# Performance work log

Measured on AMD Instinct MI355X. Metric: run time of the kernel, lower is better.

## Reference

```python
"""Two-layer hybrid decoder trunk with parallel head groups (Hymba-style) and adaLN conditioning.

Each layer:
  mixer sub-layer : h = RMSNorm(x)*(1+scale)+shift ; p = h @ W_in (one combined projection whose
                    columns are partitioned among three head groups)
                    A: chunked causal spatial gating unit (gMLP), 4 heads x 64
                    B: Griffin recurrent block (causal conv4 + RG-LRU), 6 blocks x 64
                    C: RWKV-7 time mixing (data-dependent decay, generalized delta-rule state), 6 heads x 64
                    y = concat(A,B,C) @ W_out ; x = x + gate * y
  channel sub-layer: h = RMSNorm(x)*(1+scale)+shift ; x = x + gate * ConvGLU-FFN(h)
Final RMSNorm.
Inputs : x (BATCH, SEQ, D_MODEL) f32, c (BATCH, D_MODEL) f32, per-layer weights stacked on a DEPTH axis.
Output : (BATCH, SEQ, D_MODEL).
"""
import jax, jax.numpy as jnp
from jax import lax

D_MODEL = 1024
BATCH = 8
SEQ = 4096
DEPTH = 2

HEAD_DIM = 64
D_A = D_MODEL // 4
D_B = 3 * D_MODEL // 8
D_C = 3 * D_MODEL // 8
D_MIX = D_A + D_B + D_C
N_HEADS_A = D_A // HEAD_DIM
N_BLOCKS_B = D_B // HEAD_DIM
N_HEADS_C = D_C // HEAD_DIM
CHUNK = 128
CONV_B = 4
LRU_C = 8.0
LORA_W = 64
LORA_A = 64
LORA_G = 128
D_FF = 2816
CONV_FF = 3
N_MOD = 6
EPS = 1e-6
LN_EPS = 1e-5
GN_EPS = 64e-5
P_A = 2 * D_A
P_B = 2 * D_B
P_C = 3 * D_C + LORA_W + LORA_A + LORA_G
P_IN = P_A + P_B + P_C


def rms_norm(x, g):
    xf = x.astype(jnp.float32)
    y = xf * lax.rsqrt(jnp.mean(xf * xf, axis=-1, keepdims=True) + EPS)
    return (y * g.astype(jnp.float32)).astype(x.dtype)


def causal_dwconv(x, w, b):
    k_w = w.shape[0]
    s = x.shape[1]
    xp = jnp.pad(x, ((0, 0), (k_w - 1, 0), (0, 0)))
    y = b + w[0] * xp[:, 0:s]
    for j in range(1, k_w):
        y = y + w[j] * xp[:, j:j + s]
    return y


def token_shift(x):
    return jnp.pad(x[:, :-1], ((0, 0), (1, 0), (0, 0)))


def chunked_sgu(p, ln_g, ln_b, w_s, b_s):
    z = jax.nn.gelu(p)
    u, v = jnp.split(z, 2, axis=-1)
    vf = v.astype(jnp.float32)
    mu = jnp.mean(vf, axis=-1, keepdims=True)
    var = jnp.mean(jnp.square(vf - mu), axis=-1, keepdims=True)
    v = ((vf - mu) * lax.rsqrt(var + LN_EPS) * ln_g.astype(jnp.float32) + ln_b.astype(jnp.float32)).astype(p.dtype)
    bn, s, _ = v.shape
    v = v.reshape(bn, s // CHUNK, CHUNK, N_HEADS_A, HEAD_DIM)
    mask = jnp.tril(jnp.ones((CHUNK, CHUNK), dtype=bool))
    w = jnp.where(mask, w_s, 0.0)
    mixed = jnp.einsum('hts,bnshd->bnthd', w, v) + b_s.T[None, None, :, :, None]
    return u * mixed.reshape(bn, s, D_A)


def rg_lru_block(p, conv_w, conv_b, w_ra, b_ra, w_ix, b_ix, lam):
    xr, yg = jnp.split(p, 2, axis=-1)
    xr = causal_dwconv(xr, conv_w, conv_b)
    bn, s, _ = xr.shape
    xh = xr.reshape(bn, s, N_BLOCKS_B, HEAD_DIM)
    r = jax.nn.sigmoid(jnp.einsum('bshi,hij->bshj', xh, w_ra).reshape(bn, s, D_B) + b_ra)
    i = jax.nn.sigmoid(jnp.einsum('bshi,hij->bshj', xh, w_ix).reshape(bn, s, D_B) + b_ix)
    log_a = (-LRU_C * r.astype(jnp.float32)) * jax.nn.softplus(-lam.astype(jnp.float32))
    a = jnp.exp(log_a)
    bterm = jnp.sqrt(-jnp.expm1(2.0 * log_a)) * (i * xr).astype(jnp.float32)

    def combine(left, right):
        a1, b1 = left
        a2, b2 = right
        return a1 * a2, a2 * b1 + b2

    _, h = lax.associative_scan(combine, (a, bterm), axis=1)
    return jax.nn.gelu(yg) * h.astype(p.dtype)


def rwkv7_time_mix(p, mu, w0, w2, a0, a2, g2, k_k, k_a, r_k, ln_w, ln_b):
    p = p + (token_shift(p) - p) * mu
    r, k, v, xw, xa, xg = jnp.split(
        p, [D_C, 2 * D_C, 3 * D_C, 3 * D_C + LORA_W, 3 * D_C + LORA_W + LORA_A], axis=-1)
    w = -jax.nn.softplus(-(w0 + jnp.tanh(xw) @ w2)) - 0.5
    decay = jnp.exp(-jnp.exp(w.astype(jnp.float32)))
    a = jax.nn.sigmoid(a0 + xa @ a2)
    g = jax.nn.sigmoid(xg) @ g2
    bn, s, _ = r.shape

    def heads(t):
        return t.astype(jnp.float32).reshape(bn, s, N_HEADS_C, HEAD_DIM)

    kk = heads(k * k_k)
    kk = kk * lax.rsqrt(jnp.maximum(jnp.sum(kk * kk, axis=-1, keepdims=True), 1e-24))
    k = k * (1.0 + (a - 1.0) * k_a)
    rh, kh, vh, wh, ah = heads(r), heads(k), heads(v), heads(decay), heads(a)

    def step(state, inp):
        r_t, w_t, k_t, v_t, kk_t, a_t = inp
        sa = jnp.einsum('bhvk,bhk->bhv', state, kk_t)
        state = (state * w_t[:, :, None, :]
                 - sa[..., :, None] * (kk_t * a_t)[..., None, :]
                 + v_t[..., :, None] * k_t[..., None, :])
        return state, jnp.einsum('bhvk,bhk->bhv', state, r_t)

    seq_first = [jnp.moveaxis(t, 1, 0) for t in (rh, wh, kh, vh, kk, ah)]
    state0 = jnp.zeros((bn, N_HEADS_C, HEAD_DIM, HEAD_DIM), jnp.float32)
    _, out = lax.scan(step, state0, tuple(seq_first))
    out = jnp.moveaxis(out, 0, 1)
    mean = jnp.mean(out, axis=-1, keepdims=True)
    var = jnp.mean(jnp.square(out - mean), axis=-1, keepdims=True)
    out = ((out - mean) * lax.rsqrt(var + GN_EPS) * ln_w.astype(jnp.float32).reshape(N_HEADS_C, HEAD_DIM)
           + ln_b.astype(jnp.float32).reshape(N_HEADS_C, HEAD_DIM))
    bonus = jnp.sum(rh * kh * r_k.astype(jnp.float32), axis=-1, keepdims=True) * vh
    out = (out + bonus).reshape(bn, s, D_C).astype(p.dtype)
    return out * g


def conv_glu_ffn(h, w_up, conv_w, conv_b, w_down):
    gate, val = jnp.split(h @ w_up, 2, axis=-1)
    gate = causal_dwconv(gate, conv_w, conv_b)
    return (jax.nn.silu(gate) * val) @ w_down


def setup_inputs(seed: int = 0) -> dict:
    key = jax.random.key(seed)
    ks = jax.random.split(key, 40)
    f32 = jnp.float32
    nrm = lambda k, shape, s: jax.random.normal(k, shape, f32) * s
    L = DEPTH
    u_a = jax.random.uniform(ks[15], (L, D_B), f32, 0.9, 0.999)
    s_a = u_a ** (1.0 / LRU_C)
    return {
        "x": nrm(ks[0], (BATCH, SEQ, D_MODEL), 1.0),
        "c": nrm(ks[1], (BATCH, D_MODEL), 1.0),
        "w_mod": nrm(ks[2], (L, D_MODEL, N_MOD * D_MODEL), 0.5 * D_MODEL ** -0.5),
        "b_mod": nrm(ks[3], (L, N_MOD * D_MODEL), 0.02),
        "norm_mix": 1.0 + nrm(ks[4], (L, D_MODEL), 0.02),
        "w_in": nrm(ks[5], (L, D_MODEL, P_IN), D_MODEL ** -0.5),
        "w_out": nrm(ks[6], (L, D_MIX, D_MODEL), D_MIX ** -0.5),
        "sgu_ln_g": 1.0 + nrm(ks[7], (L, D_A), 0.02),
        "sgu_ln_b": nrm(ks[8], (L, D_A), 0.02),
        "sgu_w": nrm(ks[9], (L, N_HEADS_A, CHUNK, CHUNK), 0.05),
        "sgu_b": 1.0 + nrm(ks[10], (L, N_HEADS_A, CHUNK), 0.02),
        "lru_conv_w": nrm(ks[11], (L, CONV_B, D_B), CONV_B ** -0.5),
        "lru_conv_b": nrm(ks[12], (L, D_B), 0.02),
        "lru_w_a": nrm(ks[13], (L, N_BLOCKS_B, HEAD_DIM, HEAD_DIM), HEAD_DIM ** -0.5),
        "lru_b_a": nrm(ks[14], (L, D_B), 0.02),
        "lru_w_x": nrm(ks[16], (L, N_BLOCKS_B, HEAD_DIM, HEAD_DIM), HEAD_DIM ** -0.5),
        "lru_b_x": nrm(ks[17], (L, D_B), 0.02),
        "lru_lambda": jnp.log(s_a) - jnp.log1p(-s_a),
        "rwkv_mu": jax.random.uniform(ks[18], (L, P_C), f32, 0.0, 1.0),
        "rwkv_w0": jax.random.uniform(ks[19], (L, D_C), f32, -6.0, -1.0),
        "rwkv_w2": nrm(ks[20], (L, LORA_W, D_C), 0.5 * LORA_W ** -0.5),
        "rwkv_a0": nrm(ks[21], (L, D_C), 0.1),
        "rwkv_a2": nrm(ks[22], (L, LORA_A, D_C), 0.5 * LORA_A ** -0.5),
        "rwkv_g2": nrm(ks[23], (L, LORA_G, D_C), LORA_G ** -0.5),
        "rwkv_k_k": 0.85 + nrm(ks[24], (L, D_C), 0.02),
        "rwkv_k_a": 1.0 + nrm(ks[25], (L, D_C), 0.02),
        "rwkv_r_k": nrm(ks[26], (L, N_HEADS_C, HEAD_DIM), 0.1),
        "rwkv_ln_w": 1.0 + nrm(ks[27], (L, D_C), 0.02),
        "rwkv_ln_b": nrm(ks[28], (L, D_C), 0.02),
        "norm_ffn": 1.0 + nrm(ks[29], (L, D_MODEL), 0.02),
        "ffn_w_up": nrm(ks[30], (L, D_MODEL, 2 * D_FF), D_MODEL ** -0.5),
        "ffn_conv_w": nrm(ks[31], (L, CONV_FF, D_FF), CONV_FF ** -0.5),
        "ffn_conv_b": nrm(ks[32], (L, D_FF), 0.02),
        "ffn_w_down": nrm(ks[33], (L, D_FF, D_MODEL), D_FF ** -0.5),
        "norm_final": 1.0 + nrm(ks[34], (D_MODEL,), 0.02),
    }


def reference(x, c, w_mod, b_mod, norm_mix, w_in, w_out,
              sgu_ln_g, sgu_ln_b, sgu_w, sgu_b,
              lru_conv_w, lru_conv_b, lru_w_a, lru_b_a, lru_w_x, lru_b_x, lru_lambda,
              rwkv_mu, rwkv_w0, rwkv_w2, rwkv_a0, rwkv_a2, rwkv_g2, rwkv_k_k, rwkv_k_a,
              rwkv_r_k, rwkv_ln_w, rwkv_ln_b,
              norm_ffn, ffn_w_up, ffn_conv_w, ffn_conv_b, ffn_w_down, norm_final):
    c_act = jax.nn.silu(c)
    for l in range(DEPTH):
        mod = c_act @ w_mod[l] + b_mod[l]
        sh1, sc1, gt1, sh2, sc2, gt2 = [m[:, None, :] for m in jnp.split(mod, N_MOD, axis=-1)]
        h = rms_norm(x, norm_mix[l]) * (1.0 + sc1) + sh1
        p = h @ w_in[l]
        p_a, p_b, p_c = jnp.split(p, [P_A, P_A + P_B], axis=-1)
        y_a = chunked_sgu(p_a, sgu_ln_g[l], sgu_ln_b[l], sgu_w[l], sgu_b[l])
        y_b = rg_lru_block(p_b, lru_conv_w[l], lru_conv_b[l], lru_w_a[l], lru_b_a[l],
                           lru_w_x[l], lru_b_x[l], lru_lambda[l])
        y_c = rwkv7_time_mix(p_c, rwkv_mu[l], rwkv_w0[l], rwkv_w2[l], rwkv_a0[l], rwkv_a2[l],
                             rwkv_g2[l], rwkv_k_k[l], rwkv_k_a[l], rwkv_r_k[l],
                             rwkv_ln_w[l], rwkv_ln_b[l])
        y = jnp.concatenate([y_a, y_b, y_c], axis=-1) @ w_out[l]
        x = x + gt1 * y
        h = rms_norm(x, norm_ffn[l]) * (1.0 + sc2) + sh2
        x = x + gt2 * conv_glu_ffn(h, ffn_w_up[l], ffn_conv_w[l], ffn_conv_b[l], ffn_w_down[l])
    return rms_norm(x, norm_final)
```

## Files before the change

kernel.hip:

```cpp
#include <hip/hip_runtime.h>
#include <hip/hip_cooperative_groups.h>
#include <cstdio>
#include <cstdint>
namespace pg8 {
#define PG8_LAS __attribute__((address_space(3)))
typedef unsigned short bf16_t;
typedef short bf16x8 __attribute__((ext_vector_type(8)));
typedef float f32x4 __attribute__((ext_vector_type(4)));
typedef unsigned u32x4 __attribute__((ext_vector_type(4)));
constexpr int BM = 256, BK = 64, HALF = 128, HTB = HALF * BK * 2  , STAGE_BYTES = 8 * HTB, NXCD = 8, WGM = 8;

__host__ __device__ __forceinline__ int lds_byte(int r, int c) { const int st = (r >> 4) * 2 + (c >> 5), rr = r & 15, cc = c & 31, ob = rr * 64 + cc * 2; return st * 1024 + (ob ^ (((ob >> 9) & 1) << 5)); }
__host__ __device__ __forceinline__ void stage_rc(int b, int& R, int& C) { const int st = b / 1024, sb = b % 1024, swz = sb ^ (((sb >> 9) & 1) << 5); R = (st >> 1) * 16 + swz / 64; C = (st & 1) * 32 + (swz % 64) / 2; }
__host__ __device__ __forceinline__ int perm32(int rho) { const int n = rho >> 4, i = rho & 15; return 8 * (i >> 2) + 4 * n + (i & 3); }

struct Unit { int pm, pn; };
struct Gemm { const bf16_t* A; const bf16_t* Bt; int M, N, K; };

struct StaticOrder {
    int nM, nN, nwg, G, c;
    __host__ __device__ void init(int M, int N, int G_, int c_) { nM = M / BM; nN = N / BM; nwg = nM * nN; G = G_; c = c_; }
    __host__ __device__ bool next(int i, Unit& u) const {
        const long L = (long)i * G + c; if (L >= nwg) return false;
        int wgid = (int)L; { const int q = nwg / NXCD, r = nwg % NXCD, xcd = wgid % NXCD, off = wgid / NXCD; wgid = (xcd < r ? xcd * (q + 1) : r * (q + 1) + (xcd - r) * q) + off; }
// ... 29 lines not shown
#pragma unroll
            for (int n = 0; n < 2; ++n) bv[bj][n] = bias ? *(const f32x4*)(bias + bcol0 + bj * HALF + 4 * n) : (f32x4){0.f, 0.f, 0.f, 0.f};
#pragma unroll
        for (int ai = 0; ai < 2; ++ai)
#pragma unroll
            for (int m = 0; m < 4; ++m) { bf16_t* rowp = base + (size_t)(row0 + ai * HALF + m * 16) * ldc + col0;
#pragma unroll
                for (int bj = 0; bj < 2; ++bj) { f32x4 v0 = acc[ai][bj][m][0] + bv[bj][0], v1 = acc[ai][bj][m][1] + bv[bj][1];
                    if (ACT == 1) { f32x2 a = gelu_pk((f32x2){v0[0], v0[1]}), b = gelu_pk((f32x2){v0[2], v0[3]}), c = gelu_pk((f32x2){v1[0], v1[1]}), d = gelu_pk((f32x2){v1[2], v1[3]});
                        v0 = (f32x4){a.x, a.y, b.x, b.y}; v1 = (f32x4){c.x, c.y, d.x, d.y}; }
                    v0 = v0 * sc; v1 = v1 * sc; u32x4 w; w.x = cvt_pk_bf16(v0[0], v0[1]); w.y = cvt_pk_bf16(v0[2], v0[3]); w.z = cvt_pk_bf16(v1[0], v1[1]); w.w = cvt_pk_bf16(v1[2], v1[3]);
                    *(u32x4*)(rowp + bj * HALF) = w; } }
    }
};

struct EpiRes {
    static constexpr bool PERM = false, AFTER_DRAIN = false;
    const float* base; float* out; int ldc; const float* gate; int gate_ld; int rows_per_batch;
    __device__ __forceinline__ void operator()(const f32x4 (&acc)[2][2][4][2], const Unit& u, int wr, int wc, int fr, int fq) const {
        const int row0 = u.pm * BM + wr * 64 + fr, col0 = u.pn * BM + wc * 32 + 4 * fq;
        const float* gp = gate + (size_t)((u.pm * BM) / rows_per_batch) * gate_ld + col0;
        f32x4 gv[2][2];
#pragma unroll
        for (int bj = 0; bj < 2; ++bj)
#pragma unroll
            for (int n = 0; n < 2; ++n) gv[bj][n] = *(const f32x4*)(gp + bj * HALF + n * 16);
        f32x4 pre[3][2][2];
#define ER_LOAD(slot, g_) do { const size_t off_ = (size_t)(row0 + ((g_) >> 2) * HALF + ((g_) & 3) * 16) * ldc + col0; _Pragma("unroll") for (int bj = 0; bj < 2; ++bj) _Pragma("unroll") for (int n = 0; n < 2; ++n) pre[slot][bj][n] = *(const f32x4*)(base + off_ + bj * HALF + n * 16); } while (0)
        ER_LOAD(0, 0); ER_LOAD(1, 1);
#pragma unroll
// ... 10 lines not shown
    static constexpr bool PERM = true, AFTER_DRAIN = false;
    bf16_t* G; bf16_t* V; int ldc;
    __device__ __forceinline__ void operator()(const f32x4 (&acc)[2][2][4][2], const Unit& u, int wr, int wc, int fr, int fq) const {
        const int row0 = u.pm * BM + wr * 64 + fr, col0 = u.pn * HALF + wc * 32 + 8 * fq;
#pragma unroll
        for (int ai = 0; ai < 2; ++ai)
#pragma unroll
            for (int m = 0; m < 4; ++m) { const size_t off = (size_t)(row0 + ai * HALF + m * 16) * ldc + col0;
#pragma unroll
                for (int bj = 0; bj < 2; ++bj) { const f32x4 v0 = acc[ai][bj][m][0], v1 = acc[ai][bj][m][1];
                    u32x4 w; w.x = cvt_pk_bf16(v0[0], v0[1]); w.y = cvt_pk_bf16(v0[2], v0[3]); w.z = cvt_pk_bf16(v1[0], v1[1]); w.w = cvt_pk_bf16(v1[2], v1[3]);
                    *(u32x4*)((bj ? V : G) + off) = w; } }
    }
};

template <int CTRL> __device__ __forceinline__ float dpp_keep(float old, float src) {
    return __builtin_bit_cast(float, __builtin_amdgcn_update_dpp(__builtin_bit_cast(int, old), __builtin_bit_cast(int, src), CTRL, 0xf, 0xf, false)); }
template <int CTRL> __device__ __forceinline__ float dpp_mov(float src) { return __builtin_bit_cast(float, __builtin_amdgcn_mov_dpp(__builtin_bit_cast(int, src), CTRL, 0xf, 0xf, true)); }
struct EpiGLU {
    static constexpr bool PERM = true, AFTER_DRAIN = false;
    bf16_t* H; int ldc; const float* cw; const float* cb; float* TG; float* HG; float* HV; PG8_LAS float* tail;
    __device__ __forceinline__ void operator()(const f32x4 (&acc)[2][2][4][2], const Unit& u, int wr, int wc, int fr, int fq) const {
        const int row0 = u.pm * BM + wr * 64 + fr, cl = wc * 32 + 8 * fq, col0 = u.pn * HALF + cl;
        if (fr >= 14) {
#pragma unroll
            for (int ai = 0; ai < 2; ++ai)
#pragma unroll
                for (int n = 0; n < 2; ++n) *(PG8_LAS f32x4*)(tail + ((ai * 2 + wr) * 2 + (fr - 14)) * 128 + cl + 4 * n) = acc[ai][0][3][n];
            if (wr == 1) {
#pragma unroll
                for (int n = 0; n < 2; ++n) *(f32x4*)(TG + ((size_t)u.pm * 2 + (fr - 14)) * ldc + col0 + 4 * n) = acc[1][0][3][n];
            }
        }
        if (wr == 0 && fr < 2) {
#pragma unroll
            for (int n = 0; n < 2; ++n) { *(f32x4*)(HG + ((size_t)u.pm * 2 + fr) * ldc + col0 + 4 * n) = acc[0][0][0][n]; *(f32x4*)(HV + ((size_t)u.pm * 2 + fr) * ldc + col0 + 4 * n) = acc[0][1][0][n]; }
        }
        f32x4 w0[2], w1[2], w2[2], b0[2];
#pragma unroll
        for (int n = 0; n < 2; ++n) { w0[n] = *(const f32x4*)(cw + col0 + 4 * n); w1[n] = *(const f32x4*)(cw + ldc + col0 + 4 * n); w2[n] = *(const f32x4*)(cw + 2 * ldc + col0 + 4 * n); b0[n] = *(const f32x4*)(cb + col0 + 4 * n); }
        asm volatile("s_waitcnt lgkmcnt(0)" ::: "memory"); __builtin_amdgcn_s_barrier(); asm volatile("" ::: "memory");
#pragma unroll
        for (int ai = 0; ai < 2; ++ai) {
            f32x4 t0[2], t1[2];
            const bool have = (wr == 1) || (ai == 1);
            const int sa = (wr == 1) ? ai : 0, sw = (wr == 1) ? 0 : 1;
#pragma unroll
            for (int n = 0; n < 2; ++n) {
                t0[n] = have ? *(const PG8_LAS f32x4*)(tail + ((sa * 2 + sw) * 2 + 0) * 128 + cl + 4 * n) : (f32x4){0.f, 0.f, 0.f, 0.f};
                t1[n] = have ? *(const PG8_LAS f32x4*)(tail + ((sa * 2 + sw) * 2 + 1) * 128 + cl + 4 * n) : (f32x4){0.f, 0.f, 0.f, 0.f}; }
#pragma unroll
            for (int m = 0; m < 4; ++m) {
                u32x4 wout;
#pragma unroll
                for (int n = 0; n < 2; ++n) {
                    f32x4 hv;
#pragma unroll
                    for (int i = 0; i < 4; ++i) {
                        const float g0 = acc[ai][0][m][n][i];
                        float p1, p2;
                        if (m == 0) { p1 = t1[n][i]; p2 = (fr == 0) ? t0[n][i] : t1[n][i]; }
                        else { const float pv = acc[ai][0][m - 1][n][i]; p1 = dpp_mov<0x121>(pv); p2 = dpp_mov<0x122>(pv); }
                        const float g1 = dpp_keep<0x111>(p1, g0), g2 = dpp_keep<0x112>(p2, g0);
                        const float gc = b0[n][i] + w0[n][i] * g2 + w1[n][i] * g1 + w2[n][i] * g0;
                        hv[i] = gc * __builtin_amdgcn_rcpf(1.f + __builtin_amdgcn_exp2f(-1.4426950408889634f * gc)) * acc[ai][1][m][n][i];
                    }
                    if (n == 0) { wout.x = cvt_pk_bf16(hv[0], hv[1]); wout.y = cvt_pk_bf16(hv[2], hv[3]); } else { wout.z = cvt_pk_bf16(hv[0], hv[1]); wout.w = cvt_pk_bf16(hv[2], hv[3]); }
                }
                *(u32x4*)(H + (size_t)(row0 + ai * HALF + m * 16) * ldc + col0) = wout;
            }
        }
    }
};
template <class Epi, class Sched, bool ALIGN_EPI = false, bool SP2 = false>
__device__ __forceinline__ void gemm_phase(PG8_LAS unsigned char* lds, const Gemm g, const Sched& S, const Epi& E) {
    int tid_ = threadIdx.x; asm volatile("" : "+v"(tid_));
    const int tid = tid_, wid = __builtin_amdgcn_readfirstlane(tid >> 6), lane = tid & 63, wr = wid >> 2, wc = wid & 3, fr = lane & 15, fq = lane >> 4;
    const int K = g.K, nt = K / BK;
    unsigned voffA[2], voffB[2];
#pragma unroll
    for (int i = 0; i < 2; ++i) { int R, C; stage_rc(tid * 16 + i * 8192, R, C); const int Rb = Epi::PERM ? ((R & ~31) + perm32(R & 31)) : R;
        voffA[i] = (unsigned)(R * K + C) * 2u; voffB[i] = (unsigned)(Rb * K + C) * 2u; }
    const size_t kstep = (size_t)(BK * 2);
    const size_t hstep = (size_t)HALF * K * 2;
    const size_t tstep = 2 * hstep;
    const unsigned ldsw = (unsigned)wid * 1024u;
// ... 115 lines not shown
constexpr int M = NB * SEQ;
constexpr int PIN = 2688, PINP = 2816;
constexpr int DFF = 2816, DUP = 2 * DFF;
constexpr int DA = 256, DB = 384, DC = 384;
constexpr int NMOD = 6 * DM;
constexpr int PC_OFF = 1280;
constexpr int NPHASE = 22;

constexpr size_t MiB = 1u << 20;
constexpr size_t WS_CTL = 0, CTL_ZERO_BYTES = 64 * 1024;
constexpr size_t WS_SMALL = 1 * MiB;
constexpr size_t SM_SGUW = 0, SM_LRUWA = 256 * 1024, SM_LRUWX = 352 * 1024, SM_RW2 = 448 * 1024, SM_RA2 = 544 * 1024, SM_RG2 = 640 * 1024;
constexpr size_t WS_MOD = 2 * MiB;
constexpr size_t WS_LRUS = 3 * MiB;
constexpr size_t WS_WIN = 4 * MiB, WS_WOUT = 15 * MiB, WS_WUP = 19 * MiB, WS_WDN = 41 * MiB;
constexpr size_t WS_HY = 64 * MiB;
constexpr size_t WS_P = 128 * MiB;
constexpr size_t WS_UV = 304 * MiB;
constexpr size_t WS_R = 304 * MiB, WS_K = 328 * MiB, WS_V = 352 * MiB, WS_KK = 376 * MiB, WS_BV = 400 * MiB;
constexpr size_t WS_WD = 424 * MiB;
constexpr size_t WS_Q2 = 472 * MiB;
constexpr size_t WS_TG = 496 * MiB, WS_HG = 500 * MiB, WS_HV = 504 * MiB;
constexpr size_t WS_END = 512 * MiB;
static_assert(WS_Q2 + (size_t)M * 384 * 2 <= WS_END && WS_UV + (size_t)M * DFF * 2 <= WS_END && WS_P + (size_t)M * PINP * 2 <= WS_UV, "d_ws map");
static_assert(WS_WDN + (size_t)NL * DM * DFF * 2 <= WS_HY && WS_WIN + (size_t)NL * PINP * DM * 2 <= WS_WOUT && WS_WUP + (size_t)NL * DUP * DM * 2 <= WS_WDN, "weights map");
constexpr int CW_BAR = 1024;

constexpr int RING_BYTES = 131072;
constexpr int LDSCTL_OFF = RING_BYTES, MISC_OFF = LDSCTL_OFF + 320;
constexpr int TAIL_OFF = 132096;
// ... 22 lines not shown
__device__ __forceinline__ float fexp(float x) { return __builtin_amdgcn_exp2f(x * 1.4426950408889634f); }
__device__ __forceinline__ float flog(float x) { return __builtin_amdgcn_logf(x) * 0.6931471805599453f; }
__device__ __forceinline__ float fsigmoid(float x) { return __builtin_amdgcn_rcpf(1.f + fexp(-x)); }
__device__ __forceinline__ float fgelu(float x) { const float y = 1.5957691216f * x * (1.f + 0.044715f * x * x); return x * fsigmoid(y); }
__device__ __forceinline__ float fsilu(float x) { return x * fsigmoid(x); }
__device__ __forceinline__ float fsoftplus(float x) { return fmaxf(x, 0.f) + flog(1.f + fexp(-fabsf(x))); }
__device__ __forceinline__ float fsoftplus_acc(float x) { return fmaxf(x, 0.f) + log1pf(expf(-fabsf(x))); }
__device__ __forceinline__ float ftanh(float x) { return 1.f - 2.f * __builtin_amdgcn_rcpf(1.f + fexp(2.f * x)); }
__device__ __forceinline__ float fnegexpm1(float x) {
    const float ser = -x * (1.f + x * (0.5f + x * (0.16666667f + x * (0.041666668f + x * (0.008333334f + x * 0.0013888889f)))));
    return x > -0.25f ? ser : 1.f - fexp(x);
}
__device__ __forceinline__ int opaque_tid() { int t = threadIdx.x; asm volatile("" : "+v"(t)); return t; }
template <int CTRL> __device__ __forceinline__ float dppf(float x) { return __builtin_bit_cast(float, __builtin_amdgcn_mov_dpp(__builtin_bit_cast(int, x), CTRL, 0xf, 0xf, true)); }
__device__ __forceinline__ float red16(float p) { p += dppf<0xB1>(p); p += dppf<0x4E>(p); p += dppf<0x141>(p); p += dppf<0x128>(p); return p; }
__device__ __forceinline__ float wave_sum(float v) {
#pragma unroll
    for (int o = 1; o < 64; o <<= 1) v += __shfl_xor(v, o);
    return v;
}
#define XB_TMO      128
#define XB_XCNT(j)  (256  + 64 * (j))
#define XB_XSUB(j)  (1280 + 64 * (j))
#define XB_XGEN(j)  (2304 + 64 * (j))
#define XB_TOP      3328
#define XB_TOPGEN   3392
#define XCD_BAR_WORDS 3456
#define XB_SPIN_CAP (1u << 18)

__device__ __forceinline__ unsigned xb_ld(unsigned* p)              { return __hip_atomic_load(p, __ATOMIC_RELAXED, __HIP_MEMORY_SCOPE_AGENT); }
__device__ __forceinline__ unsigned xb_add(unsigned* p, unsigned v) { return __hip_atomic_fetch_add(p, v, __ATOMIC_RELAXED, __HIP_MEMORY_SCOPE_AGENT); }
__device__ __forceinline__ unsigned xb_xcc_id() { return (unsigned)__builtin_amdgcn_s_getreg((3 << 11) | 20) & 0xFu; }
#define XB_SPIN(cond, bar) do { unsigned _sp = 0; while (cond) { __builtin_amdgcn_s_sleep(1); \
    if ((++_sp & 255u) == 0u) { if (xb_ld(&(bar)[XB_TMO])) break; if (_sp > XB_SPIN_CAP) { atomicAdd(&(bar)[XB_TMO], 1u); break; } } } } while (0)

// ... 52 lines not shown

struct Frame {
    LAS unsigned char* lds;
    volatile LAS unsigned* MISC;
    gu32* ctl;
    int wave, vcu, G;
    const float *x, *c, *w_mod, *b_mod, *norm_mix, *w_in, *w_out, *sgu_ln_g, *sgu_ln_b, *sgu_w, *sgu_b, *lru_conv_w, *lru_conv_b, *lru_w_a, *lru_b_a, *lru_w_x, *lru_b_x, *lru_lambda,
        *rwkv_mu, *rwkv_w0, *rwkv_w2, *rwkv_a0, *rwkv_a2, *rwkv_g2, *rwkv_k_k, *rwkv_k_a, *rwkv_r_k, *rwkv_ln_w, *rwkv_ln_b, *norm_ffn, *ffn_w_up, *ffn_conv_w, *ffn_conv_b, *ffn_w_down, *norm_final;
    float* out;
    bf16 *SGUW, *LRUWA, *LRUWX, *RW2, *RA2, *RG2;
    float *MOD, *LRUSA, *LRUSH;
    bf16 *WIN, *WOUT, *WUP, *WDN;
    bf16 *HY, *P, *UG, *UV, *R, *K, *V, *KK, *BV, *Q2;
    float *O, *WD;
    float *TG, *HG, *HV;
};

__device__ __forceinline__ void p0_transpose_item(const float* W, int K, int N, bf16* WT, int k0, int n0, int drow0, LAS float* scr, int lane) {
#pragma unroll 8
    for (int i = 0; i < 32; ++i) { const int kk = 2 * i + (lane >> 5); scr[kk * 33 + (lane & 31)] = W[(size_t)(k0 + kk) * N + n0 + (lane & 31)]; }
    asm volatile("s_waitcnt lgkmcnt(0)" ::: "memory");
    const int c = lane & 7;
#pragma unroll
    for (int j = 0; j < 4; ++j) { const int n = (lane >> 3) + 8 * j; const LAS float* s = scr + (8 * c) * 33 + n;
        u32x4 o; o.x = pk2(s[0 * 33], s[1 * 33]); o.y = pk2(s[2 * 33], s[3 * 33]); o.z = pk2(s[4 * 33], s[5 * 33]); o.w = pk2(s[6 * 33], s[7 * 33]);
        *(u32x4*)(WT + (size_t)(drow0 + n) * K + k0 + 8 * c) = o; }
    asm volatile("s_waitcnt lgkmcnt(0)" ::: "memory");
}
__device__ __forceinline__ void p0_prologue(Frame& F) {
    const int tid = opaque_tid(), lane = tid & 63, wave = F.wave;
// ... 84 lines not shown
        for (int j = 0; j < 4; ++j) nx[j] = ((const f32x4*)(X + (size_t)gw * DM) + lane)[64 * j];
    }
    for (int m = gw; m < M; m += NGW) {
        f32x4 v[4]; float s = 0.f;
#pragma unroll
        for (int j = 0; j < 4; ++j) { v[j] = nx[j]; s += (v[j][0] * v[j][0] + v[j][1] * v[j][1]) + (v[j][2] * v[j][2] + v[j][3] * v[j][3]); }
        if (m + NGW < M) {
#pragma unroll
            for (int j = 0; j < 4; ++j) nx[j] = ((const f32x4*)(X + (size_t)(m + NGW) * DM) + lane)[64 * j];
        }
        const float rstd = __builtin_amdgcn_rsqf(wave_sum(s) * (1.f / DM) + 1e-6f);
        f32x4* xr = (f32x4*)(X + (size_t)m * DM) + lane;
#pragma unroll
        for (int j = 0; j < 4; ++j) xr[64 * j] = (v[j] * rstd) * g[j];
    }
}

__device__ __forceinline__ void mix_chunk(Frame& F, const int l, const int ch) {
    const int wave = F.wave;
    const int n = ch & 31; const size_t r0 = (size_t)ch * 128;
    const bf16* P = F.P; bf16* Y = F.HY;
    LAS unsigned char* lds = F.lds;
#ifndef MK_MIXDUP
#define MK_MIXDUP 0
#endif
    for (int mrep = 0; mrep <= ((MK_MIXDUP) & 1); ++mrep) {
        if (mrep) __syncthreads();
        const int tid = opaque_tid(), lane = tid & 63, r = lane & 31, hh = lane >> 5;
        LAS bf16* VT = (LAS bf16*)lds;
        LAS f32x2* ST = (LAS f32x2*)(lds + 69632);
// ... 391 lines not shown
    F.G = gridDim.x; { const int bx = blockIdx.x; F.vcu = (F.G % 8 == 0) ? (bx % 8) * (F.G / 8) + bx / 8 : bx; }
    unsigned char* ws = ap->ws;
    F.ctl = (gu32*)(ws + WS_CTL);
    F.x = ap->in[0]; F.c = ap->in[1]; F.w_mod = ap->in[2]; F.b_mod = ap->in[3]; F.norm_mix = ap->in[4]; F.w_in = ap->in[5]; F.w_out = ap->in[6];
    F.sgu_ln_g = ap->in[7]; F.sgu_ln_b = ap->in[8]; F.sgu_w = ap->in[9]; F.sgu_b = ap->in[10];
    F.lru_conv_w = ap->in[11]; F.lru_conv_b = ap->in[12]; F.lru_w_a = ap->in[13]; F.lru_b_a = ap->in[14]; F.lru_w_x = ap->in[15]; F.lru_b_x = ap->in[16]; F.lru_lambda = ap->in[17];
    F.rwkv_mu = ap->in[18]; F.rwkv_w0 = ap->in[19]; F.rwkv_w2 = ap->in[20]; F.rwkv_a0 = ap->in[21]; F.rwkv_a2 = ap->in[22]; F.rwkv_g2 = ap->in[23]; F.rwkv_k_k = ap->in[24]; F.rwkv_k_a = ap->in[25];
    F.rwkv_r_k = ap->in[26]; F.rwkv_ln_w = ap->in[27]; F.rwkv_ln_b = ap->in[28]; F.norm_ffn = ap->in[29]; F.ffn_w_up = ap->in[30]; F.ffn_conv_w = ap->in[31]; F.ffn_conv_b = ap->in[32];
    F.ffn_w_down = ap->in[33]; F.norm_final = ap->in[34]; F.out = ap->out;
    F.SGUW = (bf16*)(ws + WS_SMALL + SM_SGUW); F.LRUWA = (bf16*)(ws + WS_SMALL + SM_LRUWA); F.LRUWX = (bf16*)(ws + WS_SMALL + SM_LRUWX);
    F.RW2 = (bf16*)(ws + WS_SMALL + SM_RW2); F.RA2 = (bf16*)(ws + WS_SMALL + SM_RA2); F.RG2 = (bf16*)(ws + WS_SMALL + SM_RG2);
    F.MOD = (float*)(ws + WS_MOD); F.LRUSA = (float*)(ws + WS_LRUS); F.LRUSH = F.LRUSA + 256 * DB;
    F.WIN = (bf16*)(ws + WS_WIN); F.WOUT = (bf16*)(ws + WS_WOUT); F.WUP = (bf16*)(ws + WS_WUP); F.WDN = (bf16*)(ws + WS_WDN);
    F.HY = (bf16*)(ws + WS_HY); F.P = (bf16*)(ws + WS_P); F.UG = (bf16*)(ws + WS_P); F.UV = (bf16*)(ws + WS_UV); F.O = (float*)(ws + WS_P);
    F.R = (bf16*)(ws + WS_R); F.K = (bf16*)(ws + WS_K); F.V = (bf16*)(ws + WS_V); F.KK = (bf16*)(ws + WS_KK); F.BV = (bf16*)(ws + WS_BV); F.WD = (float*)(ws + WS_WD); F.Q2 = (bf16*)(ws + WS_Q2);
    F.TG = (float*)(ws + WS_TG); F.HG = (float*)(ws + WS_HG); F.HV = (float*)(ws + WS_HV);
}
__global__ void __launch_bounds__(NWAVES * 64, 2) mk_fwd(Args args) {
    extern __shared__ __attribute__((aligned(16))) unsigned char lds_raw[];
    LAS unsigned char* const lds = (LAS unsigned char*)lds_raw;
    for (int u = threadIdx.x; u < (LDS_BYTES - LDSCTL_OFF) / 4; u += NWAVES * 64) ((LAS unsigned*)(lds + LDSCTL_OFF))[u] = 0u;
    __syncthreads();
#if MK_MODE == 2
    XcdBarrier bar = xcd_barrier_post((unsigned*)((gu32*)(args.ws + WS_CTL) + CW_BAR), (volatile LAS unsigned*)(lds + MISC_OFF) + 8);
#define GRID_BAR() xcd_barrier(bar)
#elif MK_MODE == 1
    cg::grid_group grid = cg::this_grid();
#define GRID_BAR() grid.sync()
#else
#define GRID_BAR() do { } while (0)
// ... 4 lines not shown
#define MK_PHMASK 0xFFF
#endif
#define EN(t) (((MK_PHMASK) >> (t)) & 1)
#ifndef MK_DUPMASK
#define MK_DUPMASK 0
#endif
#define REP2(t) (((MK_DUPMASK) >> (t)) & 1)
#define SEAM(k) do { if (IN(k) && IN((k) + 1)) GRID_BAR(); } while (0)
#define PH_BEGIN(t, k) if (EN(t) && IN(k)) { for (int rep = 0; rep <= REP2(t); ++rep) { if (rep) GRID_BAR(); Frame F; frame_init(F, lds); \
        const float* mod_l = F.MOD + (size_t)l * NB * NMOD; const float* Xin = (l == 0) ? F.x : F.out; (void)mod_l; (void)Xin;
#define PH_END(k) } } SEAM(k);

    { const int l = 0; PH_BEGIN(0, 0) p0_prologue(F); PH_END(0) }
    for (int l = 0; l < NL; ++l) {
        const int pb = 1 + 10 * l;
        PH_BEGIN(1, pb + 0) norm_mod_phase(F, Xin, F.norm_mix + l * DM, mod_l, 0, 1, F.HY); PH_END(pb + 0)
        PH_BEGIN(2, pb + 1) pg8::Gemm g{F.HY, F.WIN + (size_t)l * PINP * DM, M, PINP, DM}; pg8::StaticOrder S; S.init(M, PINP, F.G, (int)blockIdx.x);
            pg8::EpiBf16<0> E{F.P, PINP, nullptr, 0, 0, 1.f};
            pg8::gemm_phase<pg8::EpiBf16<0>, pg8::StaticOrder, true, true>(F.lds, g, S, E); PH_END(pb + 1)
        PH_BEGIN(3, pb + 2) for (int ch = F.vcu; ch < M / 128; ch += F.G) mix_chunk(F, l, ch); PH_END(pb + 2)
        PH_BEGIN(4, pb + 3)
            if (F.G >= 256) { if (F.vcu < 192) rwkv_scan_item(F, F.vcu); else if (rep == 0) for (int ch = F.vcu - 192; ch < M / 128; ch += F.G - 192) lru_fin_chunk(F, ch); }
            else { for (int it = F.vcu; it < 192; it += F.G) { rwkv_scan_item(F, it); __syncthreads(); } if (rep == 0) for (int ch = F.vcu; ch < M / 128; ch += F.G) lru_fin_chunk(F, ch); }
        PH_END(pb + 3)
        PH_BEGIN(5, pb + 4) rwkv_fin_phase(F, l); PH_END(pb + 4)
        PH_BEGIN(6, pb + 5) pg8::Gemm g{F.HY, F.WOUT + (size_t)l * DM * DM, M, DM, DM}; pg8::StaticOrder S; S.init(M, DM, F.G, (int)blockIdx.x);
            pg8::EpiRes E{Xin, (REP2(6) && rep == 0) ? (float*)F.P : F.out, DM, mod_l + 2 * DM, NMOD, SEQ};
            pg8::gemm_phase<pg8::EpiRes, pg8::StaticOrder, true, true>(F.lds, g, S, E); PH_END(pb + 5)
        PH_BEGIN(7, pb + 6) norm_mod_phase(F, F.out, F.norm_ffn + l * DM, mod_l, 3, 4, F.HY); PH_END(pb + 6)
        PH_BEGIN(8, pb + 7) pg8::Gemm g{F.HY, F.WUP + (size_t)l * DUP * DM, M, DUP, DM}; pg8::StaticOrder S; S.init(M, DUP, F.G, (int)blockIdx.x);
            pg8::EpiGLU E{F.UV, DFF, F.ffn_conv_w + (size_t)l * 3 * DFF, F.ffn_conv_b + (size_t)l * DFF, F.TG, F.HG, F.HV, (LAS float*)(F.lds + TAIL_OFF)};
            pg8::gemm_phase<pg8::EpiGLU, pg8::StaticOrder, true, true>(F.lds, g, S, E); PH_END(pb + 7)
        PH_BEGIN(9, pb + 8) ffn_fix_phase(F, l); PH_END(pb + 8)
        PH_BEGIN(10, pb + 9) pg8::Gemm g{F.UV, F.WDN + (size_t)l * DM * DFF, M, DM, DFF}; pg8::StaticOrder S; S.init(M, DM, F.G, (int)blockIdx.x);
            pg8::EpiRes E{F.out, (REP2(10) && rep == 0) ? (float*)F.P : F.out, DM, mod_l + 5 * DM, NMOD, SEQ};
            pg8::gemm_phase<pg8::EpiRes, pg8::StaticOrder, true, true>(F.lds, g, S, E); PH_END(pb + 9)
    }
    { const int l = 0; PH_BEGIN(11, NPHASE - 1) final_norm_phase(F, F.out, F.norm_final); PH_END(NPHASE - 1) }
#undef IN
#undef SEAM
}

extern "C" void kernel_launch(void* const* d_in, const int* in_sizes, int n_in, void* d_out, int out_size, void* d_ws, size_t ws_size, hipStream_t stream) {
    static int grid = 0;
    if (grid == 0) {
        if (n_in != 35 || in_sizes[0] != M * DM || out_size != M * DM || ws_size < WS_END) { fprintf(stderr, "kernel_launch: unexpected shapes (n_in %d, in0 %d, out %d, ws %zu); nothing launched\n", n_in, n_in > 0 ? in_sizes[0] : -1, out_size, ws_size); grid = -1; return; }
        int dev = 0, cus = 0, per_cu = 0;
        if (hipGetDevice(&dev) != hipSuccess || hipDeviceGetAttribute(&cus, hipDeviceAttributeMultiprocessorCount, dev) != hipSuccess) { grid = -1; return; }
        if (hipFuncSetAttribute((const void*)mk_fwd, hipFuncAttributeMaxDynamicSharedMemorySize, LDS_BYTES) != hipSuccess) { fprintf(stderr, "kernel_launch: hipFuncSetAttribute failed\n"); grid = -1; return; }
        if (hipOccupancyMaxActiveBlocksPerMultiprocessor(&per_cu, (const void*)mk_fwd, NWAVES * 64, LDS_BYTES) != hipSuccess || per_cu < 1) { fprintf(stderr, "kernel_launch: occupancy query says %d blocks per CU\n", per_cu); per_cu = 1; }
        (void)hipGetLastError();
// ... 21 lines not shown
```

Before: 3.222 ms.

## Fold adaLN RMSNorm into residual GEMM epilogues and consumer GEMM epilogues

Removes the standalone norm/modulation phases between residual GEMMs and the next projection. The residual epilogue now writes x, a gamma*(1+scale)-scaled bf16 copy, and per-row partial sums of squares. The consuming GEMM epilogue then applies rstd per row and adds a precomputed shift@W term (SW1/SW2, computed once in a new sw_phase), using the linearity of the matmul. This saves a full read/write pass over activations and a grid barrier per norm, but adds extra epilogue work and changes rounding order, since the unnormalized bf16 input is quantized before rstd is applied.

```diff
diff --git a/kernel.hip b/kernel.hip
--- a/kernel.hip
+++ b/kernel.hip
@@ -67,6 +67,8 @@
     }
 };
 
+typedef unsigned u32x2v __attribute__((ext_vector_type(2)));
+
 struct EpiRes {
     static constexpr bool PERM = false, AFTER_DRAIN = false;
     const float* base; float* out; int ldc; const float* gate; int gate_ld; int rows_per_batch;
@@ -107,27 +109,110 @@
     }
 };
 
+__device__ __forceinline__ float xrow16_sum(float x) {
+    auto s = __builtin_amdgcn_permlane16_swap(__float_as_uint(x), __float_as_uint(x), false, false);
+    x = __uint_as_float(s[0]) + __uint_as_float(s[1]);
+    auto t = __builtin_amdgcn_permlane32_swap(__float_as_uint(x), __float_as_uint(x), false, false);
+    return __uint_as_float(t[0]) + __uint_as_float(t[1]);
+}
+__device__ __forceinline__ void load_rstd8(const float* SS, int row0, int fq, float inv_n, float eps, float (&rstd)[8]) {
+    f32x4 p[8];
+#pragma unroll
+    for (int g = 0; g < 8; ++g) p[g] = *(const f32x4*)(SS + (size_t)(row0 + (g >> 2) * HALF + (g & 3) * 16) * 16 + 4 * fq);
+#pragma unroll
+    for (int g = 0; g < 8; ++g) rstd[g] = __builtin_amdgcn_rsqf(xrow16_sum((p[g][0] + p[g][1]) + (p[g][2] + p[g][3])) * inv_n + eps);
+}
+struct EpiResNorm {
+    static constexpr bool PERM = false, AFTER_DRAIN = false;
+    const float* base; float* out; int ldc; const float* gate; int gate_ld; int rows_per_batch; bf16_t* XS; const float* gamma; const float* sc; float* SS;
+    __device__ __forceinline__ void operator()(const f32x4 (&acc)[2][2][4][2], const Unit& u, int wr, int wc, int fr, int fq) const {
+        const int row0 = u.pm * BM + wr * 64 + fr, col0 = u.pn * BM + wc * 32 + 4 * fq;
+        const int b = (u.pm * BM) / rows_per_batch;
+        const float* gp = gate + (size_t)b * gate_ld + col0; const float* sp = sc + (size_t)b * gate_ld + col0;
+        f32x4 gv[2][2], gs[2][2];
+#pragma unroll
+        for (int bj = 0; bj < 2; ++bj)
+#pragma unroll
+            for (int n = 0; n < 2; ++n) { gv[bj][n] = *(const f32x4*)(gp + bj * HALF + n * 16); gs[bj][n] = *(const f32x4*)(gamma + col0 + bj * HALF + n * 16) * (*(const f32x4*)(sp + bj * HALF + n * 16) + 1.f); }
+        f32x4 pre[3][2][2];
+#define ER_LOAD(slot, g_) do { const size_t off_ = (size_t)(row0 + ((g_) >> 2) * HALF + ((g_) & 3) * 16) * ldc + col0; _Pragma("unroll") for (int bj = 0; bj < 2; ++bj) _Pragma("unroll") for (int n = 0; n < 2; ++n) pre[slot][bj][n] = *(const f32x4*)(base + off_ + bj * HALF + n * 16); } while (0)
+        ER_LOAD(0, 0); ER_LOAD(1, 1);
+#pragma unroll
+        for (int g = 0; g < 8; ++g) { const int ai = g >> 2, m = g & 3; const size_t off = (size_t)(row0 + ai * HALF + m * 16) * ldc + col0;
+            if (g + 2 < 8) ER_LOAD((g + 2) % 3, g + 2);
+            float ssq = 0.f;
+#pragma unroll
+            for (int bj = 0; bj < 2; ++bj)
+#pragma unroll
+                for (int n = 0; n < 2; ++n) { const f32x4 o = pre[g % 3][bj][n] + gv[bj][n] * acc[ai][bj][m][n];
+                    *(f32x4*)(out + off + bj * HALF + n * 16) = o;
+                    const f32x4 xs = o * gs[bj][n]; u32x2v w; w.x = cvt_pk_bf16(xs[0], xs[1]); w.y = cvt_pk_bf16(xs[2], xs[3]);
+                    *(u32x2v*)(XS + off + bj * HALF + n * 16) = w;
+                    ssq += (o[0] * o[0] + o[1] * o[1]) + (o[2] * o[2] + o[3] * o[3]); }
+            ssq = xrow16_sum(ssq);
+            if (fq == 0) SS[(size_t)(row0 + ai * HALF + m * 16) * 16 + 4 * u.pn + wc] = ssq; }
+#undef ER_LOAD
+    }
+};
+struct EpiBf16N {
+    static constexpr bool PERM = true, AFTER_DRAIN = false;
+    bf16_t* O; int ldc; const float* SS; const float* SW; int sw_ld; int rows_per_batch;
+    __device__ __forceinline__ void operator()(const f32x4 (&acc)[2][2][4][2], const Unit& u, int wr, int wc, int fr, int fq) const {
+        const int row0 = u.pm * BM + wr * 64 + fr, col0 = u.pn * BM + wc * 32 + 8 * fq;
+        float rstd[8]; load_rstd8(SS, row0, fq, 1.f / 1024.f, 1e-6f, rstd);
+        const float* swp = SW + (size_t)((u.pm * BM) / rows_per_batch) * sw_ld + col0;
+        f32x4 sw[2][2];
+#pragma unroll
+        for (int bj = 0; bj < 2; ++bj)
+#pragma unroll
+            for (int n = 0; n < 2; ++n) sw[bj][n] = *(const f32x4*)(swp + bj * HALF + 4 * n);
+#pragma unroll
+        for (int ai = 0; ai < 2; ++ai)
+#pragma unroll
+            for (int m = 0; m < 4; ++m) { bf16_t* rowp = O + (size_t)(row0 + ai * HALF + m * 16) * ldc + col0; const float rs = rstd[ai * 4 + m];
+#pragma unroll
+                for (int bj = 0; bj < 2; ++bj) { const f32x4 v0 = acc[ai][bj][m][0] * rs + sw[bj][0], v1 = acc[ai][bj][m][1] * rs + sw[bj][1];
+                    u32x4 w; w.x = cvt_pk_bf16(v0[0], v0[1]); w.y = cvt_pk_bf16(v0[2], v0[3]); w.z = cvt_pk_bf16(v1[0], v1[1]); w.w = cvt_pk_bf16(v1[2], v1[3]);
+                    *(u32x4*)(rowp + bj * HALF) = w; } }
+    }
+};
+
 template <int CTRL> __device__ __forceinline__ float dpp_keep(float old, float src) {
     return __builtin_bit_cast(float, __builtin_amdgcn_update_dpp(__builtin_bit_cast(int, old), __builtin_bit_cast(int, src), CTRL, 0xf, 0xf, false)); }
 template <int CTRL> __device__ __forceinline__ float dpp_mov(float src) { return __builtin_bit_cast(float, __builtin_amdgcn_mov_dpp(__builtin_bit_cast(int, src), CTRL, 0xf, 0xf, true)); }
 struct EpiGLU {
     static constexpr bool PERM = true, AFTER_DRAIN = false;
     bf16_t* H; int ldc; const float* cw; const float* cb; float* TG; float* HG; float* HV; PG8_LAS float* tail;
+    const float* SS; const float* SW; int sw_ld; int rows_per_batch;
     __device__ __forceinline__ void operator()(const f32x4 (&acc)[2][2][4][2], const Unit& u, int wr, int wc, int fr, int fq) const {
+        asm volatile("" : "+v"(fr), "+v"(fq));
         const int row0 = u.pm * BM + wr * 64 + fr, cl = wc * 32 + 8 * fq, col0 = u.pn * HALF + cl;
+        f32x4 (&ac)[2][2][4][2] = const_cast<f32x4 (&)[2][2][4][2]>(acc);
+        { float rstd[8]; load_rstd8(SS, row0, fq, 1.f / 1024.f, 1e-6f, rstd);
+          const float* swp = SW + (size_t)((u.pm * BM) / rows_per_batch) * sw_ld + u.pn * BM + cl;
+#pragma unroll
+          for (int bj = 0; bj < 2; ++bj)
+#pragma unroll
+              for (int n = 0; n < 2; ++n) { const f32x4 swv = *(const f32x4*)(swp + bj * HALF + 4 * n);
+#pragma unroll
+                  for (int ai = 0; ai < 2; ++ai)
+#pragma unroll
+                      for (int m = 0; m < 4; ++m) ac[ai][bj][m][n] = ac[ai][bj][m][n] * rstd[ai * 4 + m] + swv; } }
+#define GN(ai_, m_, n_) (acc[ai_][0][m_][n_])
+#define VN(ai_, m_, n_) (acc[ai_][1][m_][n_])
         if (fr >= 14) {
 #pragma unroll
             for (int ai = 0; ai < 2; ++ai)
 #pragma unroll
-                for (int n = 0; n < 2; ++n) *(PG8_LAS f32x4*)(tail + ((ai * 2 + wr) * 2 + (fr - 14)) * 128 + cl + 4 * n) = acc[ai][0][3][n];
+                for (int n = 0; n < 2; ++n) *(PG8_LAS f32x4*)(tail + ((ai * 2 + wr) * 2 + (fr - 14)) * 128 + cl + 4 * n) = GN(ai, 3, n);
             if (wr == 1) {
 #pragma unroll
-                for (int n = 0; n < 2; ++n) *(f32x4*)(TG + ((size_t)u.pm * 2 + (fr - 14)) * ldc + col0 + 4 * n) = acc[1][0][3][n];
+                for (int n = 0; n < 2; ++n) *(f32x4*)(TG + ((size_t)u.pm * 2 + (fr - 14)) * ldc + col0 + 4 * n) = GN(1, 3, n);
             }
         }
         if (wr == 0 && fr < 2) {
 #pragma unroll
-            for (int n = 0; n < 2; ++n) { *(f32x4*)(HG + ((size_t)u.pm * 2 + fr) * ldc + col0 + 4 * n) = acc[0][0][0][n]; *(f32x4*)(HV + ((size_t)u.pm * 2 + fr) * ldc + col0 + 4 * n) = acc[0][1][0][n]; }
+            for (int n = 0; n < 2; ++n) { *(f32x4*)(HG + ((size_t)u.pm * 2 + fr) * ldc + col0 + 4 * n) = GN(0, 0, n); *(f32x4*)(HV + ((size_t)u.pm * 2 + fr) * ldc + col0 + 4 * n) = VN(0, 0, n); }
         }
         f32x4 w0[2], w1[2], w2[2], b0[2];
 #pragma unroll
@@ -147,22 +232,24 @@
                 u32x4 wout;
 #pragma unroll
                 for (int n = 0; n < 2; ++n) {
-                    f32x4 hv;
+                    f32x4 hv; const f32x4 gcur = GN(ai, m, n), vcur = VN(ai, m, n); const f32x4 gprev = m > 0 ? GN(ai, (m > 0 ? m - 1 : 0), n) : gcur;
 #pragma unroll
                     for (int i = 0; i < 4; ++i) {
-                        const float g0 = acc[ai][0][m][n][i];
+                        const float g0 = gcur[i];
                         float p1, p2;
                         if (m == 0) { p1 = t1[n][i]; p2 = (fr == 0) ? t0[n][i] : t1[n][i]; }
-                        else { const float pv = acc[ai][0][m - 1][n][i]; p1 = dpp_mov<0x121>(pv); p2 = dpp_mov<0x122>(pv); }
+                        else { const float pv = gprev[i]; p1 = dpp_mov<0x121>(pv); p2 = dpp_mov<0x122>(pv); }
                         const float g1 = dpp_keep<0x111>(p1, g0), g2 = dpp_keep<0x112>(p2, g0);
                         const float gc = b0[n][i] + w0[n][i] * g2 + w1[n][i] * g1 + w2[n][i] * g0;
-                        hv[i] = gc * __builtin_amdgcn_rcpf(1.f + __builtin_amdgcn_exp2f(-1.4426950408889634f * gc)) * acc[ai][1][m][n][i];
+                        hv[i] = gc * __builtin_amdgcn_rcpf(1.f + __builtin_amdgcn_exp2f(-1.4426950408889634f * gc)) * vcur[i];
                     }
                     if (n == 0) { wout.x = cvt_pk_bf16(hv[0], hv[1]); wout.y = cvt_pk_bf16(hv[2], hv[3]); } else { wout.z = cvt_pk_bf16(hv[0], hv[1]); wout.w = cvt_pk_bf16(hv[2], hv[3]); }
                 }
                 *(u32x4*)(H + (size_t)(row0 + ai * HALF + m * 16) * ldc + col0) = wout;
             }
         }
+#undef GN
+#undef VN
     }
 };
 template <class Epi, class Sched, bool ALIGN_EPI = false, bool SP2 = false>
@@ -308,6 +395,7 @@
 constexpr size_t WS_MOD = 2 * MiB;
 constexpr size_t WS_LRUS = 3 * MiB;
 constexpr size_t WS_WIN = 4 * MiB, WS_WOUT = 15 * MiB, WS_WUP = 19 * MiB, WS_WDN = 41 * MiB;
+constexpr size_t WS_SS = 57 * MiB, WS_SW1 = 60 * MiB, WS_SW2 = 61 * MiB;
 constexpr size_t WS_HY = 64 * MiB;
 constexpr size_t WS_P = 128 * MiB;
 constexpr size_t WS_UV = 304 * MiB;
@@ -360,11 +448,7 @@
 __device__ __forceinline__ int opaque_tid() { int t = threadIdx.x; asm volatile("" : "+v"(t)); return t; }
 template <int CTRL> __device__ __forceinline__ float dppf(float x) { return __builtin_bit_cast(float, __builtin_amdgcn_mov_dpp(__builtin_bit_cast(int, x), CTRL, 0xf, 0xf, true)); }
 __device__ __forceinline__ float red16(float p) { p += dppf<0xB1>(p); p += dppf<0x4E>(p); p += dppf<0x141>(p); p += dppf<0x128>(p); return p; }
-__device__ __forceinline__ float wave_sum(float v) {
-#pragma unroll
-    for (int o = 1; o < 64; o <<= 1) v += __shfl_xor(v, o);
-    return v;
-}
+__device__ __forceinline__ float wave_sum(float v) { return pg8::xrow16_sum(red16(v)); }
 #define XB_TMO      128
 #define XB_XCNT(j)  (256  + 64 * (j))
 #define XB_XSUB(j)  (1280 + 64 * (j))
@@ -447,6 +531,7 @@
     bf16 *HY, *P, *UG, *UV, *R, *K, *V, *KK, *BV, *Q2;
     float *O, *WD;
     float *TG, *HG, *HV;
+    float *SS, *SW1, *SW2;
 };
 
 __device__ __forceinline__ void p0_transpose_item(const float* W, int K, int N, bf16* WT, int k0, int n0, int drow0, LAS float* scr, int lane) {
@@ -561,6 +646,58 @@
 #pragma unroll
         for (int j = 0; j < 4; ++j) xr[64 * j] = (v[j] * rstd) * g[j];
     }
+}
+
+__device__ __forceinline__ void norm0_phase(Frame& F, const float* X, const float* gamma, const float* mod_l, int sc_idx, bf16* XS) {
+    const int gw = F.vcu * NWAVES + F.wave, NGW = F.G * NWAVES, lane = opaque_tid() & 63;
+    f32x4 g[4], nx[4];
+#pragma unroll
+    for (int j = 0; j < 4; ++j) g[j] = *(const f32x4*)(gamma + 4 * (lane + 64 * j));
+    if (gw < M) {
+#pragma unroll
+        for (int j = 0; j < 4; ++j) nx[j] = ((const f32x4*)(X + (size_t)gw * DM) + lane)[64 * j];
+    }
+    for (int m = gw; m < M; m += NGW) {
+        f32x4 v[4]; float s = 0.f;
+#pragma unroll
+        for (int j = 0; j < 4; ++j) { v[j] = nx[j]; s += (v[j][0] * v[j][0] + v[j][1] * v[j][1]) + (v[j][2] * v[j][2] + v[j][3] * v[j][3]); }
+        if (m + NGW < M) {
+#pragma unroll
+            for (int j = 0; j < 4; ++j) nx[j] = ((const f32x4*)(X + (size_t)(m + NGW) * DM) + lane)[64 * j];
+        }
+        const float* mb = mod_l + (size_t)(m >> 12) * NMOD + sc_idx * DM;
+        f32x4 sc[4];
+#pragma unroll
+        for (int j = 0; j < 4; ++j) sc[j] = *(const f32x4*)(mb + 4 * (lane + 64 * j));
+        const float tot = wave_sum(s);
+        u32x2* o8 = (u32x2*)(XS + (size_t)m * DM) + lane;
+#pragma unroll
+        for (int j = 0; j < 4; ++j) o8[64 * j] = pack4(v[j] * g[j] * (sc[j] + 1.f));
+        if (lane < 4) *(f32x4*)(F.SS + (size_t)m * 16 + 4 * lane) = (f32x4){lane == 0 ? tot : 0.f, 0.f, 0.f, 0.f};
+    }
+}
+__device__ __forceinline__ void sw_phase(Frame& F) {
+    const int tid = opaque_tid(), lane = tid & 63;
+    const int gw = F.vcu * NWAVES + F.wave, NGW = F.G * NWAVES;
+    LAS float* shl = (LAS float*)F.lds;
+    for (int i = tid; i < NL * 2 * NB * DM / 4; i += NWAVES * 64) { const int e = 4 * i, k = e & 1023, b = (e >> 10) & 7, wh = (e >> 13) & 1, l = e >> 14;
+        *(LAS f32x4*)(shl + e) = *(const f32x4*)(F.MOD + (size_t)(l * NB + b) * NMOD + (wh ? 3 : 0) * DM + k); }
+    __syncthreads();
+    constexpr int NT = NL * (PINP + DUP);
+    for (int t = gw; t < NT; t += NGW) {
+        const int l = t / (PINP + DUP), r = t - l * (PINP + DUP), wh = r >= PINP ? 1 : 0, n = r - wh * PINP;
+        const bf16* wrow = (wh ? F.WUP + ((size_t)l * DUP + n) * DM : F.WIN + ((size_t)l * PINP + n) * DM) + 16 * lane;
+        const u32x4 wa = *(const u32x4*)(wrow), wb = *(const u32x4*)(wrow + 8);
+        float w[16] = {bflo(wa.x), bfhi(wa.x), bflo(wa.y), bfhi(wa.y), bflo(wa.z), bfhi(wa.z), bflo(wa.w), bfhi(wa.w), bflo(wb.x), bfhi(wb.x), bflo(wb.y), bfhi(wb.y), bflo(wb.z), bfhi(wb.z), bflo(wb.w), bfhi(wb.w)};
+        float res = 0.f;
+#pragma unroll
+        for (int b = 0; b < NB; ++b) { const LAS float* sp = shl + ((l * 2 + wh) * NB + b) * DM + 16 * lane; float a = 0.f;
+#pragma unroll
+            for (int j = 0; j < 4; ++j) { const f32x4 sv = *(const LAS f32x4*)(sp + 4 * j); a += (sv[0] * w[4 * j] + sv[1] * w[4 * j + 1]) + (sv[2] * w[4 * j + 2] + sv[3] * w[4 * j + 3]); }
+            a = wave_sum(a); if (lane == b) res = a; }
+        if (lane < NB) { float* dst = wh ? F.SW2 + ((size_t)(l * NB + lane)) * DUP + n : F.SW1 + ((size_t)(l * NB + lane)) * PINP + n; *dst = res; }
+    }
+    __syncthreads();
 }
 
 __device__ __forceinline__ void mix_chunk(Frame& F, const int l, const int ch) {
@@ -982,6 +1119,7 @@
     F.WIN = (bf16*)(ws + WS_WIN); F.WOUT = (bf16*)(ws + WS_WOUT); F.WUP = (bf16*)(ws + WS_WUP); F.WDN = (bf16*)(ws + WS_WDN);
     F.HY = (bf16*)(ws + WS_HY); F.P = (bf16*)(ws + WS_P); F.UG = (bf16*)(ws + WS_P); F.UV = (bf16*)(ws + WS_UV); F.O = (float*)(ws + WS_P);
     F.R = (bf16*)(ws + WS_R); F.K = (bf16*)(ws + WS_K); F.V = (bf16*)(ws + WS_V); F.KK = (bf16*)(ws + WS_KK); F.BV = (bf16*)(ws + WS_BV); F.WD = (float*)(ws + WS_WD); F.Q2 = (bf16*)(ws + WS_Q2);
+    F.SS = (float*)(ws + WS_SS); F.SW1 = (float*)(ws + WS_SW1); F.SW2 = (float*)(ws + WS_SW2);
     F.TG = (float*)(ws + WS_TG); F.HG = (float*)(ws + WS_HG); F.HV = (float*)(ws + WS_HV);
 }
 __global__ void __launch_bounds__(NWAVES * 64, 2) mk_fwd(Args args) {
@@ -1016,10 +1154,10 @@
     { const int l = 0; PH_BEGIN(0, 0) p0_prologue(F); PH_END(0) }
     for (int l = 0; l < NL; ++l) {
         const int pb = 1 + 10 * l;
-        PH_BEGIN(1, pb + 0) norm_mod_phase(F, Xin, F.norm_mix + l * DM, mod_l, 0, 1, F.HY); PH_END(pb + 0)
+        if (l == 0) { PH_BEGIN(1, pb + 0) sw_phase(F); norm0_phase(F, F.x, F.norm_mix, mod_l, 1, F.HY); PH_END(pb + 0) }
         PH_BEGIN(2, pb + 1) pg8::Gemm g{F.HY, F.WIN + (size_t)l * PINP * DM, M, PINP, DM}; pg8::StaticOrder S; S.init(M, PINP, F.G, (int)blockIdx.x);
-            pg8::EpiBf16<0> E{F.P, PINP, nullptr, 0, 0, 1.f};
-            pg8::gemm_phase<pg8::EpiBf16<0>, pg8::StaticOrder, true, true>(F.lds, g, S, E); PH_END(pb + 1)
+            pg8::EpiBf16N E{F.P, PINP, F.SS, F.SW1 + (size_t)l * NB * PINP, PINP, SEQ};
+            pg8::gemm_phase<pg8::EpiBf16N, pg8::StaticOrder, true, true>(F.lds, g, S, E); PH_END(pb + 1)
         PH_BEGIN(3, pb + 2) for (int ch = F.vcu; ch < M / 128; ch += F.G) mix_chunk(F, l, ch); PH_END(pb + 2)
         PH_BEGIN(4, pb + 3)
             if (F.G >= 256) { if (F.vcu < 192) rwkv_scan_item(F, F.vcu); else if (rep == 0) for (int ch = F.vcu - 192; ch < M / 128; ch += F.G - 192) lru_fin_chunk(F, ch); }
@@ -1027,16 +1165,17 @@
         PH_END(pb + 3)
         PH_BEGIN(5, pb + 4) rwkv_fin_phase(F, l); PH_END(pb + 4)
         PH_BEGIN(6, pb + 5) pg8::Gemm g{F.HY, F.WOUT + (size_t)l * DM * DM, M, DM, DM}; pg8::StaticOrder S; S.init(M, DM, F.G, (int)blockIdx.x);
-            pg8::EpiRes E{Xin, (REP2(6) && rep == 0) ? (float*)F.P : F.out, DM, mod_l + 2 * DM, NMOD, SEQ};
-            pg8::gemm_phase<pg8::EpiRes, pg8::StaticOrder, true, true>(F.lds, g, S, E); PH_END(pb + 5)
-        PH_BEGIN(7, pb + 6) norm_mod_phase(F, F.out, F.norm_ffn + l * DM, mod_l, 3, 4, F.HY); PH_END(pb + 6)
-        PH_BEGIN(8, pb + 7) pg8::Gemm g{F.HY, F.WUP + (size_t)l * DUP * DM, M, DUP, DM}; pg8::StaticOrder S; S.init(M, DUP, F.G, (int)blockIdx.x);
-            pg8::EpiGLU E{F.UV, DFF, F.ffn_conv_w + (size_t)l * 3 * DFF, F.ffn_conv_b + (size_t)l * DFF, F.TG, F.HG, F.HV, (LAS float*)(F.lds + TAIL_OFF)};
+            pg8::EpiResNorm E{Xin, F.out, DM, mod_l + 2 * DM, NMOD, SEQ, F.P, F.norm_ffn + l * DM, mod_l + 4 * DM, F.SS};
+            pg8::gemm_phase<pg8::EpiResNorm, pg8::StaticOrder, true, true>(F.lds, g, S, E); PH_END(pb + 5)
+        PH_BEGIN(8, pb + 7) pg8::Gemm g{F.P, F.WUP + (size_t)l * DUP * DM, M, DUP, DM}; pg8::StaticOrder S; S.init(M, DUP, F.G, (int)blockIdx.x);
+            pg8::EpiGLU E{F.UV, DFF, F.ffn_conv_w + (size_t)l * 3 * DFF, F.ffn_conv_b + (size_t)l * DFF, F.TG, F.HG, F.HV, (LAS float*)(F.lds + TAIL_OFF), F.SS, F.SW2 + (size_t)l * NB * DUP, DUP, SEQ};
             pg8::gemm_phase<pg8::EpiGLU, pg8::StaticOrder, true, true>(F.lds, g, S, E); PH_END(pb + 7)
         PH_BEGIN(9, pb + 8) ffn_fix_phase(F, l); PH_END(pb + 8)
         PH_BEGIN(10, pb + 9) pg8::Gemm g{F.UV, F.WDN + (size_t)l * DM * DFF, M, DM, DFF}; pg8::StaticOrder S; S.init(M, DM, F.G, (int)blockIdx.x);
-            pg8::EpiRes E{F.out, (REP2(10) && rep == 0) ? (float*)F.P : F.out, DM, mod_l + 5 * DM, NMOD, SEQ};
-            pg8::gemm_phase<pg8::EpiRes, pg8::StaticOrder, true, true>(F.lds, g, S, E); PH_END(pb + 9)
+            if (l + 1 < NL) { pg8::EpiResNorm E{F.out, F.out, DM, mod_l + 5 * DM, NMOD, SEQ, F.HY, F.norm_mix + (l + 1) * DM, mod_l + (size_t)NB * NMOD + 1 * DM, F.SS};
+                pg8::gemm_phase<pg8::EpiResNorm, pg8::StaticOrder, true, true>(F.lds, g, S, E); }
+            else { pg8::EpiRes E{F.out, F.out, DM, mod_l + 5 * DM, NMOD, SEQ};
+                pg8::gemm_phase<pg8::EpiRes, pg8::StaticOrder, true, true>(F.lds, g, S, E); } PH_END(pb + 9)
     }
     { const int l = 0; PH_BEGIN(11, NPHASE - 1) final_norm_phase(F, F.out, F.norm_final); PH_END(NPHASE - 1) }
 #undef IN
```

Result: faster. 3.137 ms (-2.6%).
